# Performance work log

Measured on AMD Instinct MI355X. Metric: run time of the kernel, lower is better.

Reference implementation:

```python
"""Two-layer hybrid streaming-encoder trunk with sandwich RMSNorm.

Layer 0 (even): forgetting attention (FoX) heads and multi-scale causal pooling
(PoolFormer style) channel groups run in parallel. One combined input projection
feeds both, their outputs are concatenated and go through one output projection.
Layer 1 (odd): Griffin recurrent block (GeLU gate branch, width-4 causal depthwise
conv, RG-LRU linear recurrence). Every layer is followed by a SwiGLU FFN. Each
sub-layer computes x <- x + RMSNorm_post(f(RMSNorm_pre(x))).

Inputs: x (BATCH, SEQ, D_MODEL) float32 plus per-layer parameters (stacked over
layers of the same kind). Output: (BATCH, SEQ, D_MODEL).
All mixers are frame-causal, which implies chunk-causality for CHUNK = 64.
"""
import jax, jax.numpy as jnp
from jax import lax

D_MODEL = 1024
BATCH = 4
SEQ = 8192
DEPTH = 2

Q_BLOCK = 128
FOX_HEADS = 8
FOX_HEAD_DIM = 64
FOX_WIDTH = FOX_HEADS * FOX_HEAD_DIM
POOL_WINDOWS = (2, 4, 8, 16)
POOL_GROUPS = len(POOL_WINDOWS)
POOL_WIDTH = D_MODEL - FOX_WIDTH
POOL_GROUP_DIM = POOL_WIDTH // POOL_GROUPS
EVEN_IN_WIDTH = 3 * FOX_WIDTH + FOX_HEADS + POOL_WIDTH
LRU_WIDTH = D_MODEL
LRU_HEADS = 4
LRU_HEAD_DIM = LRU_WIDTH // LRU_HEADS
CONV_WIDTH = 4
LRU_C = 8.0
D_FF = -(-8 * D_MODEL // (3 * 256)) * 256
RMS_EPS = 1e-6


def rmsnorm(x, g):
    xf = x.astype(jnp.float32)
    y = xf * lax.rsqrt(jnp.mean(xf * xf, axis=-1, keepdims=True) + RMS_EPS)
    return (y * g.astype(jnp.float32)).astype(x.dtype)


def swiglu(h, w_gate, w_up, w_down):
    return (jax.nn.silu(h @ w_gate) * (h @ w_up)) @ w_down


def forgetting_attention(q, k, v, log_f):
    """q,k,v: (B,S,H,Dh); log_f: (B,S,H) float32. Returns (B,S,H*Dh).
    logit[t,s] = q_t.k_s/sqrt(Dh) + c_t - c_s, c = cumsum(log f), s <= t."""
    B, S, H, Dh = q.shape
    n_blk = S // Q_BLOCK
    scale = Dh ** -0.5
    c = jnp.cumsum(log_f, axis=1).transpose(0, 2, 1)
    q_blocks = q.reshape(B, n_blk, Q_BLOCK, H, Dh).transpose(1, 0, 3, 2, 4)
    c_blocks = c.reshape(B, H, n_blk, Q_BLOCK).transpose(2, 0, 1, 3)
    k_pos = jnp.arange(S, dtype=jnp.int32)

    def one_block(args):
        qb, cb, i = args
        s = jnp.einsum('bhqd,bshd->bhqs', qb, k, preferred_element_type=jnp.float32)
        s = s * scale + cb[..., None] - c[:, :, None, :]
        q_pos = i * Q_BLOCK + jnp.arange(Q_BLOCK, dtype=jnp.int32)
        mask = k_pos[None, :] <= q_pos[:, None]
        s = jnp.where(mask, s, -jnp.inf)
        p = jax.nn.softmax(s, axis=-1)
        return jnp.einsum('bhqs,bshd->bqhd', p.astype(v.dtype), v)

    out = lax.map(one_block, (q_blocks, c_blocks, jnp.arange(n_blk, dtype=jnp.int32)))
    return out.transpose(1, 0, 2, 3, 4).reshape(B, S, H * Dh)


def multiscale_pool(u, pool_w, pool_scale):
    """u: (B,S,POOL_WIDTH). Group g: trailing mean over POOL_WINDOWS[g] frames
    (cumulative-sum form, count excludes padding) minus the token, then a
    per-group linear map and a per-channel scale."""
    B, S, _ = u.shape
    uf = u.astype(jnp.float32).reshape(B, S, POOL_GROUPS, POOL_GROUP_DIM)
    cs = jnp.cumsum(uf, axis=1)
    t1 = jnp.arange(1, S + 1, dtype=jnp.float32)
    pooled = []
    for g, w in enumerate(POOL_WINDOWS):
        cg = cs[:, :, g]
        lagged = jnp.pad(cg, ((0, 0), (w, 0), (0, 0)))[:, :S]
        mean = (cg - lagged) / jnp.minimum(t1, float(w))[None, :, None]
        pooled.append(mean - uf[:, :, g])
    pooled = jnp.stack(pooled, axis=2)
    mixed = jnp.einsum('bsgd,gde->bsge', pooled, pool_w.astype(jnp.float32))
    return (mixed.reshape(B, S, POOL_WIDTH) * pool_scale.astype(jnp.float32)).astype(u.dtype)


def even_mixer(h, w_in, b_f, pool_w, pool_scale, w_out):
    B, S, _ = h.shape
    proj = h @ w_in
    q, k, v, f_logit, u = jnp.split(
        proj, [FOX_WIDTH, 2 * FOX_WIDTH, 3 * FOX_WIDTH, 3 * FOX_WIDTH + FOX_HEADS], axis=-1)
    q = q.reshape(B, S, FOX_HEADS, FOX_HEAD_DIM)
    k = k.reshape(B, S, FOX_HEADS, FOX_HEAD_DIM)
    v = v.reshape(B, S, FOX_HEADS, FOX_HEAD_DIM)
    log_f = jax.nn.log_sigmoid(f_logit.astype(jnp.float32) + b_f.astype(jnp.float32))
    attn = forgetting_attention(q, k, v, log_f)
    pool = multiscale_pool(u, pool_w, pool_scale)
    return jnp.concatenate([attn, pool.astype(attn.dtype)], axis=-1) @ w_out


def causal_depthwise_conv(x, conv_w, conv_b):
    """x: (B,S,C); conv_w: (CONV_WIDTH,C); left-padded so output t sees t-3..t."""
    C = x.shape[-1]
    y = lax.conv_general_dilated(
        x, conv_w[:, None, :], window_strides=(1,), padding=[(CONV_WIDTH - 1, 0)],
        dimension_numbers=('NWC', 'WIO', 'NWC'), feature_group_count=C)
    return y + conv_b


def rg_lru(x, w_a, b_a, w_x, b_x, lam):
    """x: (B,S,W). h_t = a_t h_{t-1} + sqrt(1-a_t^2) (i_t x_t), a_t = sigmoid(lam)^(c r_t)."""
    B, S, W = x.shape
    xf = x.astype(jnp.float32)
    xh = xf.reshape(B, S, LRU_HEADS, LRU_HEAD_DIM)
    r = jax.nn.sigmoid(jnp.einsum('bshd,hde->bshe', xh, w_a.astype(jnp.float32)).reshape(B, S, W)
                       + b_a.astype(jnp.float32))
    i = jax.nn.sigmoid(jnp.einsum('bshd,hde->bshe', xh, w_x.astype(jnp.float32)).reshape(B, S, W)
                       + b_x.astype(jnp.float32))
    log_a = -LRU_C * r * jax.nn.softplus(-lam.astype(jnp.float32))
    a = jnp.exp(log_a)
    b = jnp.sqrt(-jnp.expm1(2.0 * log_a)) * (i * xf)

    def combine(c1, c2):
        a1, b1 = c1
        a2, b2 = c2
        return a1 * a2, a2 * b1 + b2

    _, hs = lax.associative_scan(combine, (a, b), axis=1)
    return hs.astype(x.dtype)


def odd_mixer(h, w_in, conv_w, conv_b, w_a, b_a, w_x, b_x, lam, w_out):
    proj = h @ w_in
    gate, xr = jnp.split(proj, 2, axis=-1)
    xr = causal_depthwise_conv(xr, conv_w, conv_b)
    y = rg_lru(xr, w_a, b_a, w_x, b_x, lam)
    return (jax.nn.gelu(gate) * y) @ w_out


def setup_inputs(seed: int = 0) -> dict:
    key = jax.random.key(seed)
    ks = jax.random.split(key, 32)
    f32 = jnp.float32
    ne = (DEPTH + 1) // 2
    no = DEPTH // 2

    def nrm(k, shape, scale):
        return jax.random.normal(k, shape, f32) * scale

    def gain(k, shape):
        return 1.0 + 0.05 * jax.random.normal(k, shape, f32)

    u = jax.random.uniform(ks[24], (no, LRU_WIDTH), f32, minval=0.9, maxval=0.999)
    s = u ** (1.0 / LRU_C)
    lam = jnp.log(s) - jnp.log1p(-s)
    return {
        "x": jax.random.normal(ks[0], (BATCH, SEQ, D_MODEL), f32),
        "mix_pre_g": gain(ks[1], (DEPTH, D_MODEL)),
        "mix_post_g": gain(ks[2], (DEPTH, D_MODEL)),
        "ffn_pre_g": gain(ks[3], (DEPTH, D_MODEL)),
        "ffn_post_g": gain(ks[4], (DEPTH, D_MODEL)),
        "ffn_w_gate": nrm(ks[5], (DEPTH, D_MODEL, D_FF), D_MODEL ** -0.5),
        "ffn_w_up": nrm(ks[6], (DEPTH, D_MODEL, D_FF), D_MODEL ** -0.5),
        "ffn_w_down": nrm(ks[7], (DEPTH, D_FF, D_MODEL), D_FF ** -0.5),
        "ev_w_in": nrm(ks[8], (ne, D_MODEL, EVEN_IN_WIDTH), D_MODEL ** -0.5),
        "ev_b_f": jax.random.uniform(ks[9], (ne, FOX_HEADS), f32, minval=1.0, maxval=6.0),
        "ev_pool_w": nrm(ks[10], (ne, POOL_GROUPS, POOL_GROUP_DIM, POOL_GROUP_DIM), POOL_GROUP_DIM ** -0.5),
        "ev_pool_scale": 1.0 + 0.1 * jax.random.normal(ks[11], (ne, POOL_WIDTH), f32),
        "ev_w_out": nrm(ks[12], (ne, D_MODEL, D_MODEL), D_MODEL ** -0.5),
        "od_w_in": nrm(ks[13], (no, D_MODEL, 2 * LRU_WIDTH), D_MODEL ** -0.5),
        "od_conv_w": nrm(ks[14], (no, CONV_WIDTH, LRU_WIDTH), CONV_WIDTH ** -0.5),
        "od_conv_b": nrm(ks[15], (no, LRU_WIDTH), 0.01),
        "od_w_a": nrm(ks[16], (no, LRU_HEADS, LRU_HEAD_DIM, LRU_HEAD_DIM), LRU_HEAD_DIM ** -0.5),
        "od_b_a": nrm(ks[17], (no, LRU_WIDTH), 0.01),
        "od_w_x": nrm(ks[18], (no, LRU_HEADS, LRU_HEAD_DIM, LRU_HEAD_DIM), LRU_HEAD_DIM ** -0.5),
        "od_b_x": nrm(ks[19], (no, LRU_WIDTH), 0.01),
        "od_lam": lam,
        "od_w_out": nrm(ks[20], (no, LRU_WIDTH, D_MODEL), LRU_WIDTH ** -0.5),
    }


def reference(x, mix_pre_g, mix_post_g, ffn_pre_g, ffn_post_g, ffn_w_gate, ffn_w_up, ffn_w_down,
              ev_w_in, ev_b_f, ev_pool_w, ev_pool_scale, ev_w_out,
              od_w_in, od_conv_w, od_conv_b, od_w_a, od_b_a, od_w_x, od_b_x, od_lam, od_w_out):
    for layer in range(DEPTH):
        h = rmsnorm(x, mix_pre_g[layer])
        if layer % 2 == 0:
            e = layer // 2
            m = even_mixer(h, ev_w_in[e], ev_b_f[e], ev_pool_w[e], ev_pool_scale[e], ev_w_out[e])
        else:
            o = layer // 2
            m = odd_mixer(h, od_w_in[o], od_conv_w[o], od_conv_b[o], od_w_a[o], od_b_a[o],
                          od_w_x[o], od_b_x[o], od_lam[o], od_w_out[o])
        x = x + rmsnorm(m, mix_post_g[layer])
        h = rmsnorm(x, ffn_pre_g[layer])
        x = x + rmsnorm(swiglu(h, ffn_w_gate[layer], ffn_w_up[layer], ffn_w_down[layer]), ffn_post_g[layer])
    return x
```

## Files before the change

### kernel.hip

```cpp
#include <hip/hip_runtime.h>
#include <hip/hip_cooperative_groups.h>
#include <cstdio>
#include <cstdint>
#include <cmath>
namespace cg = cooperative_groups;
namespace pg8 {
#define PG8_LAS __attribute__((address_space(3)))
typedef unsigned short bf16_t;
typedef short bf16x8 __attribute__((ext_vector_type(8)));
typedef float f32x4 __attribute__((ext_vector_type(4)));
typedef unsigned u32x4 __attribute__((ext_vector_type(4)));
constexpr int BM = 256, BK = 64, HALF = 128, HTB = HALF * BK * 2  , STAGE_BYTES = 8 * HTB, NXCD = 8, WGM = 8;

__host__ __device__ __forceinline__ int lds_byte(int r, int c) { const int st = (r >> 4) * 2 + (c >> 5), rr = r & 15, cc = c & 31, ob = rr * 64 + cc * 2; return st * 1024 + (ob ^ (((ob >> 9) & 1) << 5)); }
__host__ __device__ __forceinline__ void stage_rc(int b, int& R, int& C) { const int st = b / 1024, sb = b % 1024, swz = sb ^ (((sb >> 9) & 1) << 5); R = (st >> 1) * 16 + swz / 64; C = (st & 1) * 32 + (swz % 64) / 2; }
__host__ __device__ __forceinline__ int perm32(int rho) { const int n = rho >> 4, i = rho & 15; return 8 * (i >> 2) + 4 * n + (i & 3); }

struct Unit { int pm, pn; };
struct Gemm { const bf16_t* A; const bf16_t* Bt; int M, N, K; };

struct StaticOrder {
    int nM, nN, nwg, G, c;
    __host__ __device__ void init(int M, int N, int G_, int c_) { nM = M / BM; nN = N / BM; nwg = nM * nN; G = G_; c = c_; }
    __host__ __device__ bool next(int i, Unit& u) const {
// ... 249 lines not shown
        bf16_t* base = H + u.pn * 128 + wc * 32 + 8 * fq; const int row0 = u.pm * 256 + wr * 64 + fr;
        for (int rep_e = 0; rep_e <= PROBE_DUP_EPI; ++rep_e) { asm volatile("" ::: "memory");
#pragma unroll
        for (int ai = 0; ai < 2; ++ai)
#pragma unroll
            for (int m = 0; m < 4; ++m) { bf16_t* rowp = base + (size_t)(row0 + ai * 128 + m * 16) * DFF; const float rs = RS(row0 + ai * 128 + m * 16);
                float o[8];
#pragma unroll
                for (int n = 0; n < 2; ++n)
#pragma unroll
                    for (int i = 0; i < 4; ++i) { const float g = acc[ai][0][m][n][i] * rs, up = acc[ai][1][m][n][i] * rs; o[n * 4 + i] = g * fast_sigmoid(g) * up; }
                u32x4 w; w.x = pk2(o[0], o[1]); w.y = pk2(o[2], o[3]); w.z = pk2(o[4], o[5]); w.w = pk2(o[6], o[7]);
                *(u32x4*)rowp = w; }
        }
    }
};
template <bool RSL> struct EpiOddIn {
    static constexpr bool PERM = true, AFTER_DRAIN = false;
    bf16_t* G; bf16_t* XR; RowScale<RSL> RS;
    __device__ __forceinline__ void operator()(const f32x4 (&acc)[2][2][4][2], const Unit& u, int wr, int wc, int fr, int fq) const {
        const bool isg = u.pn < 4;
        bf16_t* base = (isg ? G : XR) + (u.pn & 3) * 256 + wc * 32 + 8 * fq; const int row0 = u.pm * 256 + wr * 64 + fr;
#pragma unroll
        for (int ai = 0; ai < 2; ++ai)
#pragma unroll
            for (int m = 0; m < 4; ++m) { bf16_t* rowp = base + (size_t)(row0 + ai * 128 + m * 16) * 1024; const float rs = RS(row0 + ai * 128 + m * 16);
#pragma unroll
                for (int bj = 0; bj < 2; ++bj) { f32x4 v0 = acc[ai][bj][m][0] * rs, v1 = acc[ai][bj][m][1] * rs;
                    if (isg) {
#pragma unroll
                        for (int i = 0; i < 4; ++i) { v0[i] = gelu_tanh(v0[i]); v1[i] = gelu_tanh(v1[i]); } }
                    u32x4 w; w.x = pk2(v0[0], v0[1]); w.y = pk2(v0[2], v0[3]); w.z = pk2(v1[0], v1[1]); w.w = pk2(v1[2], v1[3]);
                    *(u32x4*)(rowp + bj * 128) = w; } }
    }
};
struct EpiGates {
    static constexpr bool PERM = true, AFTER_DRAIN = false;
    const bf16_t* XC; const float* b_a; const float* b_x; const float* LU; bf16_t* LA; bf16_t* BV;
    __device__ __forceinline__ void operator()(const f32x4 (&acc)[2][2][4][2], const Unit& u, int wr, int wc, int fr, int fq) const {
        asm volatile("" : "+v"(fr), "+v"(fq));
        const int h = u.pm >> 7, j = u.pn & 1, cl = j * 128 + wc * 32 + 8 * fq, c = h * 256 + cl;
        const int t0 = (u.pm & 127) * 256 + wr * 64 + fr;
        f32x4 ba[2], bx[2], lu[2]; u32x4 xw[2][4];
#pragma unroll
        for (int n = 0; n < 2; ++n) { ba[n] = *(const f32x4*)(b_a + c + 4 * n); bx[n] = *(const f32x4*)(b_x + c + 4 * n); lu[n] = *(const f32x4*)(LU + c + 4 * n); }
#pragma unroll
        for (int ai = 0; ai < 2; ++ai)
#pragma unroll
            for (int m = 0; m < 4; ++m) xw[ai][m] = *(const u32x4*)(XC + ((size_t)h * T + t0 + ai * 128 + m * 16) * 256 + cl);
#pragma unroll
        for (int ai = 0; ai < 2; ++ai)
#pragma unroll
            for (int m = 0; m < 4; ++m) { const int t = t0 + ai * 128 + m * 16; const u32x4 x = xw[ai][m];
                const float xc[8] = {bf_lo(x.x), bf_hi(x.x), bf_lo(x.y), bf_hi(x.y), bf_lo(x.z), bf_hi(x.z), bf_lo(x.w), bf_hi(x.w)};
                float lv[8], x2v[8], gx[8], bv[8];
#pragma unroll
                for (int i = 0; i < 8; ++i) { const int n = i >> 2, e = i & 3; const float rp = acc[ai][0][m][n][e] + ba[n][e], ip = acc[ai][1][m][n][e] + bx[n][e];
                    const float r = fast_sigmoid(rp), ig = fast_sigmoid(ip); const float la = r * lu[n][e];
                    lv[i] = la * LOG2E; x2v[i] = 2.f * la; gx[i] = ig * xc[i]; }
                bool bigl = false;
#pragma unroll
                for (int i = 0; i < 8; ++i) bigl |= (x2v[i] <= -0.25f);
                const bool big = __any(bigl);
#pragma unroll
                for (int i = 0; i < 8; ++i) { const float x2 = x2v[i];
                    float om = -x2 * (1.f + x2 * (0.5f + x2 * (0.16666667f + x2 * (0.041666668f + x2 * (0.008333334f + x2 * 0.0013888889f)))));
                    if (big) { const float dr = 1.f - __expf(x2); om = x2 > -0.25f ? om : dr; }
                    bv[i] = __builtin_amdgcn_sqrtf(fmaxf(om, 0.f)) * gx[i]; }
                u32x4 lw; lw.x = pk2(lv[0], lv[1]); lw.y = pk2(lv[2], lv[3]); lw.z = pk2(lv[4], lv[5]); lw.w = pk2(lv[6], lv[7]);
                u32x4 w; w.x = pk2(bv[0], bv[1]); w.y = pk2(bv[2], bv[3]); w.z = pk2(bv[4], bv[5]); w.w = pk2(bv[6], bv[7]);
                *(u32x4*)(LA + (size_t)t * 1024 + c) = lw; *(u32x4*)(BV + (size_t)t * 1024 + c) = w; }
    }
};
struct GatesOrder {
    int G, c;
    __device__ bool next(int i, Unit& u) const { const long L = (long)i * G + c; if (L >= 1024) return false; const int l = (int)L; u.pm = l >> 1; u.pn = 2 * (u.pm >> 7) + (l & 1); return true; }
    __device__ __forceinline__ void a_ready(const Unit&) const {}
    __device__ __forceinline__ void done(const Unit&) const {}
};
__device__ __forceinline__ void tr_item(const float* __restrict__ W, int ld, int k0, int c0, bf16_t* __restrict__ WT, int Kd, int drow0, LAS float* scr, int lane, const float* __restrict__ gk = nullptr) {
    const int r8 = lane >> 3, ch = lane & 7;
    f32x4 v[8];
#pragma unroll
    for (int i = 0; i < 8; ++i) v[i] = *(const f32x4*)(W + (size_t)(k0 + r8 + 8 * i) * ld + c0 + 4 * ch);
    if (gk) {
#pragma unroll
        for (int i = 0; i < 8; ++i) v[i] = v[i] * gk[k0 + r8 + 8 * i]; }
#pragma unroll
    for (int i = 0; i < 8; ++i) { LAS float* d = scr + (r8 + 8 * i) * 33 + 4 * ch; d[0] = v[i][0]; d[1] = v[i][1]; d[2] = v[i][2]; d[3] = v[i][3]; }
    asm volatile("s_waitcnt lgkmcnt(0)" ::: "memory");
    const int c = lane & 7;
#pragma unroll
    for (int j = 0; j < 4; ++j) { const int n = (lane >> 3) + 8 * j; const LAS float* s = scr + (8 * c) * 33 + n;
        u32x4 o; o.x = pk2(s[0 * 33], s[1 * 33]); o.y = pk2(s[2 * 33], s[3 * 33]); o.z = pk2(s[4 * 33], s[5 * 33]); o.w = pk2(s[6 * 33], s[7 * 33]);
        *(u32x4*)(WT + (size_t)(drow0 + n) * Kd + k0 + 8 * c) = o; }
    asm volatile("s_waitcnt lgkmcnt(0)" ::: "memory");
}
__device__ __forceinline__ void phase0(const Args& a, unsigned char* lds, int tid, int lane, int wave) {
    unsigned char* ws = a.ws;
    LAS float* scr = (LAS float*)lds + wave * 4096;
    const int gw = blockIdx.x * 8 + wave, NGW = gridDim.x * 8;
    constexpr int NITEMS = 768 + 512 + 5632 + 2816 + 1024 + 256 + 512;
    for (int it = gw; it < NITEMS; it += NGW) {
        int r = it;
        if (r < 768) { const int kb = r / 48, nb = r % 48; tr_item(a.in[I_EV_WIN], EV_IN, 64 * kb, 32 * nb, (bf16_t*)(ws + WS_WIN0), 1024, 32 * nb, scr, lane, a.in[I_MIX_PRE]); continue; } r -= 768;
        if (r < 512) { const int kb = r / 32, nb = r % 32; tr_item(a.in[I_EV_WOUT], 1024, 64 * kb, 32 * nb, (bf16_t*)(ws + WS_WOUT0), 1024, 32 * nb, scr, lane); continue; } r -= 512;
        if (r < 5632) { const int which = r / 1408; r %= 1408; const int l = which >> 1, up = which & 1, kb = r / 88, nb = r % 88, c0 = 32 * nb;
            const float* src = (up ? a.in[I_WUP] : a.in[I_WGATE]) + (size_t)l * 1024 * DFF; bf16_t* dst = (bf16_t*)(ws + (l ? WS_WGU1 : WS_WGU0));
            tr_item(src, DFF, 64 * kb, c0, dst, 1024, 256 * (c0 >> 7) + 128 * up + (c0 & 127), scr, lane, a.in[I_FFN_PRE] + l * 1024); continue; } r -= 5632;
        if (r < 2816) { const int l = r / 1408; r %= 1408; const int kb = r / 32, nb = r % 32;
            tr_item(a.in[I_WDOWN] + (size_t)l * DFF * 1024, 1024, 64 * kb, 32 * nb, (bf16_t*)(ws + (l ? WS_WD1 : WS_WD0)), DFF, 32 * nb, scr, lane); continue; } r -= 2816;
        if (r < 1024) { const int kb = r / 64, nb = r % 64; tr_item(a.in[I_OD_WIN], 2048, 64 * kb, 32 * nb, (bf16_t*)(ws + WS_WIN1), 1024, 32 * nb, scr, lane, a.in[I_MIX_PRE] + 1024); continue; } r -= 1024;
        if (r < 256) { const int which = r / 128; r %= 128; const int h = r / 32; r %= 32; const int kb = r / 8, nb = r % 8, c0 = 32 * nb;
            const float* src = (which ? a.in[I_OD_WX] : a.in[I_OD_WA]) + (size_t)h * 65536;
            tr_item(src, 256, 64 * kb, c0, (bf16_t*)(ws + WS_WAX), 256, 512 * h + 256 * (c0 >> 7) + 128 * which + (c0 & 127), scr, lane); continue; } r -= 256;
        { const int kb = r / 32, nb = r % 32; tr_item(a.in[I_OD_WOUT], 1024, 64 * kb, 32 * nb, (bf16_t*)(ws + WS_WOUT1), 1024, 32 * nb, scr, lane); }
    }
    for (int u = blockIdx.x; u < 256; u += gridDim.x) {
        const int g = u >> 6, k0 = (u & 63) * 16;
        float* As = (float*)lds; float* Wp = As + 16 * 128;
        __syncthreads();
        { const int row = tid >> 5, c4 = tid & 31; ((f32x4*)As)[tid] = *(const f32x4*)(a.in[I_EV_WIN] + (size_t)(k0 + row) * EV_IN + 1544 + g * 128 + c4 * 4); }
        for (int i = tid; i < 128 * 32; i += 512) ((f32x4*)Wp)[i] = *(const f32x4*)(a.in[I_EV_POOLW] + (size_t)g * 16384 + i * 4);
        __syncthreads();
        const int e = tid & 127, kq = tid >> 7;
        float acc[4] = {0.f, 0.f, 0.f, 0.f};
        for (int d = 0; d < 128; d += 4) {
            const float w0 = Wp[(d + 0) * 128 + e], w1 = Wp[(d + 1) * 128 + e], w2 = Wp[(d + 2) * 128 + e], w3 = Wp[(d + 3) * 128 + e];
#pragma unroll
            for (int i = 0; i < 4; ++i) { const f32x4 av = *(const f32x4*)(As + (kq * 4 + i) * 128 + d); acc[i] += av[0] * w0 + av[1] * w1 + av[2] * w2 + av[3] * w3; }
        }
        const float sc = a.in[I_EV_POOLS][g * 128 + e];
#pragma unroll
        for (int i = 0; i < 4; ++i) acc[i] *= sc * a.in[I_MIX_PRE][k0 + kq * 4 + i];
        u32x2 w; w.x = pk2(acc[0], acc[1]); w.y = pk2(acc[2], acc[3]);
        *(u32x2*)((bf16_t*)(ws + WS_WIN0) + (size_t)(1536 + g * 128 + e) * 1024 + k0 + kq * 4) = w;
    }
    if (blockIdx.x == gridDim.x - 1) for (int c = tid; c < 1024; c += 512) ((float*)(ws + WS_LU))[c] = -8.f * softplus_f(-a.in[I_OD_LAM][c]);
    __syncthreads();
    float* wf = (float*)lds;
    for (int i = tid; i < 8192; i += 512) { const int hd = i & 7, k = i >> 3; wf[hd * 1024 + k] = a.in[I_EV_WIN][(size_t)k * EV_IN + 1536 + hd]; }
    __syncthreads();
    f32x4 g4[4];
#pragma unroll
    for (int j = 0; j < 4; ++j) g4[j] = *(const f32x4*)(a.in[I_MIX_PRE] + 256 * j + 4 * lane);
    const float bfl = a.in[I_EV_BF][lane & 7];
    bf16_t* XN = (bf16_t*)(ws + WS_XN); float* LOGF = (float*)(ws + WS_LOGF);
    f32x4 vn[4];
    if (gw < T) {
#pragma unroll
        for (int j = 0; j < 4; ++j) vn[j] = *(const f32x4*)(a.in[I_X] + (size_t)gw * 1024 + 4 * lane + 256 * j); }
    for (int row = gw; row < T; row += NGW) {
        f32x4 v[4]; float ss = 0.f;
#pragma unroll
        for (int j = 0; j < 4; ++j) { v[j] = vn[j]; ss += (v[j][0] * v[j][0] + v[j][1] * v[j][1]) + (v[j][2] * v[j][2] + v[j][3] * v[j][3]); }
        if (row + NGW < T) {
#pragma unroll
            for (int j = 0; j < 4; ++j) vn[j] = *(const f32x4*)(a.in[I_X] + (size_t)(row + NGW) * 1024 + 4 * lane + 256 * j); }
        const float rstd = 1.f / sqrtf(wave_sum(ss) * (1.f / 1024.f) + RMS_EPS);
        bf16_t* xo = XN + (size_t)row * 1024 + 4 * lane;
#pragma unroll
        for (int j = 0; j < 4; ++j) { u32x2 w; w.x = pk2(v[j][0], v[j][1]); w.y = pk2(v[j][2], v[j][3]); *(u32x2*)(xo + 256 * j) = w; v[j] = v[j] * rstd * g4[j]; }
        if (lane == 0) ((float*)(ws + WS_RS))[row] = rstd;
        float d[8];
#pragma unroll
        for (int hd = 0; hd < 8; ++hd) { float s = 0.f;
#pragma unroll
            for (int j = 0; j < 4; ++j) { const f32x4 w = *(const f32x4*)(wf + hd * 1024 + 256 * j + 4 * lane); s += (v[j][0] * w[0] + v[j][1] * w[1]) + (v[j][2] * w[2] + v[j][3] * w[3]); }
            d[hd] = s; }
        float e1 = 0.f;
#pragma unroll
        for (int hd = 0; hd < 8; ++hd) { const float tsum = wave_sum(d[hd]); if ((lane & 7) == hd) e1 = tsum; }
        if (lane < 8) { const float z = e1 + bfl; LOGF[(size_t)row * 8 + lane] = fminf(z, 0.f) - log1pf(__expf(-fabsf(z))); }
    }
}
__device__ __forceinline__ void cumsum_phase(const Args& a, unsigned char* lds, int tid, int lane, int wave) {
    float* sm = (float*)lds;
    const float* LOGF = (const float*)(a.ws + WS_LOGF); float* C2 = (float*)(a.ws + WS_C2);
    for (int bh = blockIdx.x; bh < 32; bh += gridDim.x) {
        const int b = bh >> 3, hd = bh & 7;
        float v[16]; float tot = 0.f;
#pragma unroll
        for (int i = 0; i < 16; ++i) { v[i] = LOGF[((size_t)b * SEQ + tid * 16 + i) * 8 + hd]; tot += v[i]; v[i] = tot; }
        float inc = tot;
#pragma unroll
        for (int o = 1; o < 64; o <<= 1) { const float t = __shfl_up(inc, o); if (lane >= o) inc += t; }
        __syncthreads();
        if (lane == 63) sm[wave] = inc;
        __syncthreads();
        float base = 0.f;
        for (int w = 0; w < wave; ++w) base += sm[w];
        const float excl = base + inc - tot;
        float* o = C2 + (size_t)bh * SEQ + tid * 16;
        u32x2* kc = (u32x2*)(a.ws + WS_KC) + (size_t)bh * SEQ + tid * 16;
#pragma unroll
        for (int i = 0; i < 16; ++i) { const float c = (excl + v[i]) * LOG2E; o[i] = c;
            const unsigned hi = pk2(c, 0.f) & 0xffffu; const float r1 = c - bf_lo(hi); const unsigned mid = pk2(r1, 0.f) & 0xffffu; const float r2 = r1 - bf_lo(mid); const unsigned lo = pk2(r2, 0.f) & 0xffffu;
            u32x2 w; w.x = hi | (mid << 16); w.y = lo; kc[i] = w; }
    }
    __syncthreads();
}
__device__ __forceinline__ void pool_phase(const Args& a, int tid) {
    const bf16_t* __restrict__ U = (const bf16_t*)(a.ws + WS_QKVU) + (size_t)3 * T * 512; bf16_t* __restrict__ CAT = (bf16_t*)(a.ws + WS_CAT);
    const int ch = tid & 63, ts = tid >> 6, g = ch >> 4, w = 2 << g;
    for (int u = blockIdx.x; u < T / 128; u += gridDim.x) {
        const int t0 = u * 128 + ts * 16, pos0 = t0 & (SEQ - 1);
        const bf16_t* up = U + (size_t)t0 * 512 + ch * 8;
        float s[8];
#pragma unroll
        for (int i = 0; i < 8; ++i) s[i] = 0.f;
        for (int j = 1; j <= w; ++j) if (pos0 - j >= 0) { const u32x4 x = *(const u32x4*)(up - (long)j * 512);
            s[0] += bf_lo(x.x); s[1] += bf_hi(x.x); s[2] += bf_lo(x.y); s[3] += bf_hi(x.y); s[4] += bf_lo(x.z); s[5] += bf_hi(x.z); s[6] += bf_lo(x.w); s[7] += bf_hi(x.w); }
        for (int i = 0; i < 16; ++i) {
            const int pos = pos0 + i;
            const u32x4 x = *(const u32x4*)(up + (size_t)i * 512);
            const float c[8] = {bf_lo(x.x), bf_hi(x.x), bf_lo(x.y), bf_hi(x.y), bf_lo(x.z), bf_hi(x.z), bf_lo(x.w), bf_hi(x.w)};
#pragma unroll
            for (int k = 0; k < 8; ++k) s[k] += c[k];
            if (pos >= w) { const u32x4 y = *(const u32x4*)(up + (long)(i - w) * 512);
                s[0] -= bf_lo(y.x); s[1] -= bf_hi(y.x); s[2] -= bf_lo(y.y); s[3] -= bf_hi(y.y); s[4] -= bf_lo(y.z); s[5] -= bf_hi(y.z); s[6] -= bf_lo(y.w); s[7] -= bf_hi(y.w); }
            const float inv = 1.f / (float)(pos + 1 < w ? pos + 1 : w);
            u32x4 o; o.x = pk2(s[0] * inv - c[0], s[1] * inv - c[1]); o.y = pk2(s[2] * inv - c[2], s[3] * inv - c[3]); o.z = pk2(s[4] * inv - c[4], s[5] * inv - c[5]); o.w = pk2(s[6] * inv - c[6], s[7] * inv - c[7]);
            *(u32x4*)(CAT + (size_t)(t0 + i) * 1024 + 512 + ch * 8) = o;
        }
    }
}
__device__ __forceinline__ bf16x8 pack8(const f32x16& S, int o) {
    u32x4 w; w.x = pk2(S[o], S[o + 1]); w.y = pk2(S[o + 2], S[o + 3]); w.z = pk2(S[o + 4], S[o + 5]); w.w = pk2(S[o + 6], S[o + 7]);
    return __builtin_bit_cast(bf16x8, w);
}
typedef short s16x4 __attribute__((ext_vector_type(4)));
__device__ __forceinline__ s16x4 vtr(const unsigned char* p) { return __builtin_bit_cast(s16x4, __builtin_amdgcn_ds_read_tr16_b64_v4i16((LAS s16x4*)p)); }
__device__ __forceinline__ void attn_unit(unsigned char* lds, const bf16_t* __restrict__ Qg, const bf16_t* __restrict__ Kg, const bf16_t* __restrict__ Vg, const float* __restrict__ Cg,
                                          const u32x2* __restrict__ KCg, const unsigned* kmaxp, bf16_t* __restrict__ CAT, int b, int h, int qb, int tid, int lane, int wave) {
    constexpr int KS = 144, TB = 64 * KS, VS = 192, VTB = 64 * VS; constexpr float ATT_THR = 12.f;
    unsigned char* Kb = lds; unsigned char* Vb = lds + 3 * TB; u32x2* KCb = (u32x2*)(lds + 3 * TB + 3 * VTB);
    const int r32 = lane & 31, hh = lane >> 5;
    const size_t rowbase = (size_t)b * SEQ;
    const int q0 = qb * 256 + wave * 32, NT = 4 * (qb + 1);
    bf16x8 qf[4];
    { const bf16_t* qp = Qg + (rowbase + q0 + r32) * 512 + h * 64 + hh * 8;
#pragma unroll
      for (int ks = 0; ks < 4; ++ks) qf[ks] = *(const bf16x8*)(qp + ks * 16); }
    const float cq = Cg[(size_t)(b * 8 + h) * SEQ + q0 + r32];
    const unsigned qa_w = hh ? 0u : 0xBF80BF80u, qa_w2 = hh ? 0u : 0x0000BF80u, kmask = hh ? 0u : 0xffffffffu;
    const bf16x8 qaug = __builtin_bit_cast(bf16x8, (u32x4){qa_w, qa_w2, 0u, 0u});
    float ql1 = 0.f;
#pragma unroll
    for (int ks = 0; ks < 4; ++ks) { const u32x4 w = __builtin_bit_cast(u32x4, qf[ks]);
#pragma unroll
        for (int i = 0; i < 4; ++i) { const float lo = bf_lo(w[i]), hi = bf_hi(w[i]); ql1 += lo * lo + hi * hi; } }
    ql1 += __shfl_xor(ql1, 32);
#pragma unroll
    for (int o = 1; o < 32; o <<= 1) ql1 = fmaxf(ql1, __shfl_xor(ql1, o));
    float* red = (float*)(lds + 3 * TB + 3 * VTB + 2048);
    if (lane == 0) red[wave] = ql1;
    __syncthreads();
    float qmx = red[0];
#pragma unroll
    for (int w = 1; w < 8; ++w) qmx = fmaxf(qmx, red[w]);
    const float qkb = sqrtf(qmx * 2.f * __uint_as_float(__hip_atomic_load(kmaxp, __ATOMIC_RELAXED, __HIP_MEMORY_SCOPE_AGENT))) * 1.03f;
    int t_begin;
    { const float* cseq = Cg + (size_t)(b * 8 + h) * SEQ; const float cfirst = cseq[256 * qb];
      const unsigned long long b0 = __ballot((lane < NT) && ((64 * lane + 63 >= 256 * qb) || (cfirst - cseq[64 * lane + 63] + qkb >= -140.f)));
      if (b0 != 0ull) t_begin = __builtin_ctzll(b0);
      else { const int tt = lane + 64; const unsigned long long b1 = __ballot((tt < NT) && ((64 * tt + 63 >= 256 * qb) || (cfirst - cseq[64 * tt + 63] + qkb >= -140.f))); t_begin = 64 + __builtin_ctzll(b1); }
      t_begin = __builtin_amdgcn_readfirstlane(t_begin); }
    const bf16_t* ksrc = Kg + (rowbase + (tid >> 3)) * 512 + h * 64 + (tid & 7) * 8;
    const bf16_t* vsrc = Vg + (rowbase + (tid >> 3)) * 512 + h * 64 + (tid & 7) * 8;
    const u32x2* csrc = KCg + (size_t)(b * 8 + h) * SEQ;
    const int kdst = (tid >> 3) * KS + (tid & 7) * 16;
    const int vdst = (tid >> 3) * VS + (tid & 7) * 16;
    const int vtr_off = (4 * hh + ((lane & 15) >> 2)) * VS + (16 * ((lane >> 4) & 1) + 4 * (lane & 3)) * 2;
    u32x4 kreg, vreg; u32x2 creg = (u32x2){0u, 0u};
#define ATT_LOAD(tt) do { kreg = *(const u32x4*)(ksrc + (size_t)(tt) * 64 * 512); vreg = *(const u32x4*)(vsrc + (size_t)(tt) * 64 * 512); if (tid < 64) creg = csrc[(tt) * 64 + tid]; } while (0)
#define ATT_STAGE(buf) do { *(u32x4*)(Kb + (buf) * TB + kdst) = kreg; *(u32x4*)(Vb + (buf) * VTB + vdst) = vreg; \
        if (tid < 64) KCb[(buf) * 64 + tid] = creg; } while (0)
    ATT_LOAD(t_begin); ATT_STAGE(0);
    if (t_begin + 1 < NT) { ATT_LOAD(t_begin + 1); ATT_STAGE(1); }
    __syncthreads();
    bf16x8 kf[8]; u32x2 c0w, c1w;
#define ATT_KFETCH(slot) do { const unsigned char* kb_ = Kb + (slot) * TB + r32 * KS + hh * 16; \
        _Pragma("unroll") for (int ks = 0; ks < 4; ++ks) { kf[2 * ks] = *(const bf16x8*)(kb_ + ks * 32); kf[2 * ks + 1] = *(const bf16x8*)(kb_ + 32 * KS + ks * 32); } \
        c0w = KCb[(slot) * 64 + r32]; c1w = KCb[(slot) * 64 + 32 + r32]; } while (0)
    ATT_KFETCH(0);
    f32x16 O0, O1, cinit;
#pragma unroll
    for (int r = 0; r < 16; ++r) { O0[r] = 0.f; O1[r] = 0.f; cinit[r] = cq; }
    float mref = 0.f, l = 0.f;
    int s_cur = 0, s_nxt = 1, s_nn = 2;
    for (int t = t_begin; t < NT; ++t) {
        const int cur = s_cur;
        if (t + 2 < NT) ATT_LOAD(t + 2);
        if (64 * t <= q0 + 31) {
            const bf16x8 ka0 = __builtin_bit_cast(bf16x8, (u32x4){c0w.x & kmask, c0w.y & kmask, 0u, 0u}), ka1 = __builtin_bit_cast(bf16x8, (u32x4){c1w.x & kmask, c1w.y & kmask, 0u, 0u});
            __builtin_amdgcn_s_setprio(1);
            f32x16 S0 = __builtin_amdgcn_mfma_f32_32x32x16_bf16(ka0, qaug, cinit, 0, 0, 0), S1 = __builtin_amdgcn_mfma_f32_32x32x16_bf16(ka1, qaug, cinit, 0, 0, 0);
#pragma unroll
            for (int ks = 0; ks < 4; ++ks) { S0 = __builtin_amdgcn_mfma_f32_32x32x16_bf16(kf[2 * ks], qf[ks], S0, 0, 0, 0); S1 = __builtin_amdgcn_mfma_f32_32x32x16_bf16(kf[2 * ks + 1], qf[ks], S1, 0, 0, 0); }
            __builtin_amdgcn_s_setprio(0);
            if (t + 1 < NT && 64 * (t + 1) <= q0 + 31) ATT_KFETCH(s_nxt);
            if (64 * t + 63 > q0) { const int qg = q0 + r32;
#pragma unroll
                for (int r = 0; r < 16; ++r) { const int kv = 64 * t + (r & 3) + 8 * (r >> 2) + 4 * hh; if (kv > qg) S0[r] = -INFINITY; if (kv + 32 > qg) S1[r] = -INFINITY; } }
            float mx = fmaxf(fmaxf(S0[0], S1[0]), S0[1]);
#pragma unroll
            for (int r = 1; r < 16; ++r) mx = fmaxf(fmaxf(mx, S1[r]), r + 1 < 16 ? S0[r + 1] : S1[r]);
            mx = fmaxf(mx, __shfl_xor(mx, 32));
            if (__builtin_expect(__any(mx > ATT_THR), 0)) {
                const float dl = fmaxf(mx, 0.f), f = __builtin_amdgcn_exp2f(-dl); mref += dl; l *= f;
#pragma unroll
                for (int r = 0; r < 16; ++r) { S0[r] -= dl; S1[r] -= dl; O0[r] *= f; O1[r] *= f; cinit[r] = cq - mref; }
            }
            float ps = 0.f;
#pragma unroll
            for (int r = 0; r < 16; ++r) { S0[r] = __builtin_amdgcn_exp2f(S0[r]); S1[r] = __builtin_amdgcn_exp2f(S1[r]); ps += S0[r] + S1[r]; }
            l += ps;
            bf16x8 pf[4]; pf[0] = pack8(S0, 0); pf[1] = pack8(S0, 8); pf[2] = pack8(S1, 0); pf[3] = pack8(S1, 8);
            const unsigned char* vb = Vb + cur * VTB + vtr_off;
            __builtin_amdgcn_s_setprio(1);
#pragma unroll
            for (int kk = 0; kk < 4; ++kk) {
                const s16x4 l0 = vtr(vb + (16 * kk) * VS), h0 = vtr(vb + (16 * kk + 8) * VS), l1 = vtr(vb + (16 * kk) * VS + 64), h1 = vtr(vb + (16 * kk + 8) * VS + 64);
                const bf16x8 v0 = (bf16x8){l0[0], l0[1], l0[2], l0[3], h0[0], h0[1], h0[2], h0[3]}, v1 = (bf16x8){l1[0], l1[1], l1[2], l1[3], h1[0], h1[1], h1[2], h1[3]};
                O0 = __builtin_amdgcn_mfma_f32_32x32x16_bf16(v0, pf[kk], O0, 0, 0, 0); O1 = __builtin_amdgcn_mfma_f32_32x32x16_bf16(v1, pf[kk], O1, 0, 0, 0); }
            __builtin_amdgcn_s_setprio(0);
        }
        if (t + 2 < NT) ATT_STAGE(s_nn);
        __syncthreads();
        { const int tmp_ = s_cur; s_cur = s_nxt; s_nxt = s_nn; s_nn = tmp_; }
    }
#undef ATT_STAGE
#undef ATT_LOAD
#undef ATT_KFETCH
    const float inv = 1.f / (l + __shfl_xor(l, 32));
    bf16_t* op = CAT + (rowbase + q0 + r32) * 1024 + h * 64 + 4 * hh;
#pragma unroll
    for (int g = 0; g < 4; ++g) {
        u32x2 w0, w1; w0.x = pk2(O0[4 * g] * inv, O0[4 * g + 1] * inv); w0.y = pk2(O0[4 * g + 2] * inv, O0[4 * g + 3] * inv);
        w1.x = pk2(O1[4 * g] * inv, O1[4 * g + 1] * inv); w1.y = pk2(O1[4 * g + 2] * inv, O1[4 * g + 3] * inv);
        *(u32x2*)(op + 8 * g) = w0; *(u32x2*)(op + 32 + 8 * g) = w1; }
}
__device__ __forceinline__ void attn_phase(const Args& a, unsigned char* lds, int tid, int lane, int wave) {
    const bf16_t* Q = (const bf16_t*)(a.ws + WS_QKVU); const bf16_t* K = Q + (size_t)T * 512; const bf16_t* V = K + (size_t)T * 512;
    const float* C2 = (const float*)(a.ws + WS_C2); bf16_t* CAT = (bf16_t*)(a.ws + WS_CAT);
    unsigned* ctl = (unsigned*)(a.ws + WS_CTL2);
    volatile int* tk = (volatile int*)(lds + 131072 + 1024);
    const int own = (int)(__builtin_amdgcn_s_getreg((3 << 11) | 20) & 7u);
    for (int qi = 0; qi < 8; ++qi) {
        const int q = (own + qi) & 7;
        for (;;) {
            __syncthreads();
            if (wave == 0 && lane == 0) *tk = (int)__hip_atomic_fetch_add(ctl + 64 * (1 + q), 1u, __ATOMIC_RELAXED, __HIP_MEMORY_SCOPE_AGENT);
            __syncthreads();
            const int ticket = *tk;
            if (ticket >= 128) break;
            const int qb = 31 - (ticket >> 2), bh = 4 * q + (ticket & 3);
            attn_unit(lds, Q, K, V, C2, (const u32x2*)(a.ws + WS_KC), ctl + bh, CAT, bh >> 3, bh & 7, qb, tid, lane, wave);
        }
    }
}
template <bool XIN_F32, bool LAST>
__device__ __forceinline__ void ew_phase(const bf16_t* __restrict__ Mb, const float* __restrict__ xin32, const bf16_t* __restrict__ XBin, bf16_t* __restrict__ XBout, float* __restrict__ xout32,
                                         const float* __restrict__ gpost, float* __restrict__ RS, int lane, int wave) {
    const int gw = blockIdx.x * 8 + wave, NGW = gridDim.x * 8;
    f32x4 gp[4];
#pragma unroll
    for (int j = 0; j < 4; ++j) gp[j] = *(const f32x4*)(gpost + 256 * j + 4 * lane);
    for (int row0 = gw; row0 < T; row0 += 4 * NGW) {
        u32x2 mw[4][4]; u32x2 xw[4][4]; f32x4 xf[XIN_F32 ? 4 : 1][4];
#pragma unroll
        for (int k = 0; k < 4; ++k) { const int row = row0 + k * NGW; if (row < T) { const size_t off = (size_t)row * 1024 + 4 * lane;
#pragma unroll
            for (int j = 0; j < 4; ++j) { mw[k][j] = *(const u32x2*)(Mb + off + 256 * j);
                if (XIN_F32) xf[XIN_F32 ? k : 0][j] = *(const f32x4*)(xin32 + off + 256 * j); else xw[k][j] = *(const u32x2*)(XBin + off + 256 * j); } } }
#pragma unroll
        for (int k = 0; k < 4; ++k) { const int row = row0 + k * NGW; if (row < T) { const size_t off = (size_t)row * 1024 + 4 * lane;
            f32x4 mv[4], xv[4]; float ss = 0.f;
#pragma unroll
            for (int j = 0; j < 4; ++j) { mv[j] = (f32x4){bf_lo(mw[k][j].x), bf_hi(mw[k][j].x), bf_lo(mw[k][j].y), bf_hi(mw[k][j].y)};
                if (XIN_F32) xv[j] = xf[XIN_F32 ? k : 0][j]; else xv[j] = (f32x4){bf_lo(xw[k][j].x), bf_hi(xw[k][j].x), bf_lo(xw[k][j].y), bf_hi(xw[k][j].y)};
                ss += (mv[j][0] * mv[j][0] + mv[j][1] * mv[j][1]) + (mv[j][2] * mv[j][2] + mv[j][3] * mv[j][3]); }
            const float rstd = 1.f / sqrtf(wave_sum(ss) * (1.f / 1024.f) + RMS_EPS);
            float s2 = 0.f;
#pragma unroll
            for (int j = 0; j < 4; ++j) { xv[j] = xv[j] + mv[j] * rstd * gp[j];
                if (LAST) *(f32x4*)(xout32 + off + 256 * j) = xv[j];
                else { u32x2 w; w.x = pk2(xv[j][0], xv[j][1]); w.y = pk2(xv[j][2], xv[j][3]); *(u32x2*)(XBout + off + 256 * j) = w;
                    const f32x4 q = (f32x4){bf_lo(w.x), bf_hi(w.x), bf_lo(w.y), bf_hi(w.y)};
                    s2 += (q[0] * q[0] + q[1] * q[1]) + (q[2] * q[2] + q[3] * q[3]); } }
            if (!LAST) { const float r2 = 1.f / sqrtf(wave_sum(s2) * (1.f / 1024.f) + RMS_EPS); if (lane == 0) RS[row] = r2; } } }
    }
}
__device__ __forceinline__ void conv_phase(const Args& a, int tid) {
    const bf16_t* __restrict__ XR = (const bf16_t*)(a.ws + WS_XR); bf16_t* __restrict__ XC = (bf16_t*)(a.ws + WS_XC);
    const int ch = tid & 127, tq = tid >> 7, c = ch * 8;
    float w[4][8], bb[8];
#pragma unroll
    for (int i = 0; i < 8; ++i) { bb[i] = a.in[I_OD_CONVB][c + i];
#pragma unroll
        for (int j = 0; j < 4; ++j) w[j][i] = a.in[I_OD_CONVW][j * 1024 + c + i]; }
    for (int u = blockIdx.x; u < T / 128; u += gridDim.x) {
        const int t0 = u * 128 + tq * 32, pos0 = t0 & (SEQ - 1);
        float x3[8], x2[8], x1[8];
#define LDROW(dst, tt, ok) do { u32x4 x_ = (u32x4){0u, 0u, 0u, 0u}; if (ok) x_ = *(const u32x4*)(XR + (size_t)(tt) * 1024 + c); \
            dst[0] = bf_lo(x_.x); dst[1] = bf_hi(x_.x); dst[2] = bf_lo(x_.y); dst[3] = bf_hi(x_.y); dst[4] = bf_lo(x_.z); dst[5] = bf_hi(x_.z); dst[6] = bf_lo(x_.w); dst[7] = bf_hi(x_.w); } while (0)
        LDROW(x3, t0 - 3, pos0 >= 3); LDROW(x2, t0 - 2, pos0 >= 2); LDROW(x1, t0 - 1, pos0 >= 1);
        for (int i = 0; i < 32; ++i) {
            const int t = t0 + i; float x0[8]; LDROW(x0, t, true);
            float o[8];
#pragma unroll
            for (int k = 0; k < 8; ++k) { o[k] = bb[k] + w[0][k] * x3[k] + w[1][k] * x2[k] + w[2][k] * x1[k] + w[3][k] * x0[k]; x3[k] = x2[k]; x2[k] = x1[k]; x1[k] = x0[k]; }
            u32x4 ow; ow.x = pk2(o[0], o[1]); ow.y = pk2(o[2], o[3]); ow.z = pk2(o[4], o[5]); ow.w = pk2(o[6], o[7]);
            *(u32x4*)(XC + ((size_t)(c >> 8) * T + t) * 256 + (c & 255)) = ow;
        }
#undef LDROW
    }
}
#define SCAN_LD2(A, B, i0) do { _Pragma("unroll") for (int i_ = 0; i_ < 16; ++i_) { A[i_] = *(const unsigned*)(ap + (size_t)((i0) + i_) * 1024); B[i_] = *(const unsigned*)(bp + (size_t)((i0) + i_) * 1024); } } while (0)
#define SCAN_LD3(A, B, Gv, i0) do { _Pragma("unroll") for (int i_ = 0; i_ < 16; ++i_) { A[i_] = *(const unsigned*)(ap + (size_t)((i0) + i_) * 1024); B[i_] = *(const unsigned*)(bp + (size_t)((i0) + i_) * 1024); \
        Gv[i_] = *(const unsigned*)(gp + (size_t)((i0) + i_) * 1024); } } while (0)
__device__ __forceinline__ void scan1_phase(const Args& a, int tid) {
    const bf16_t* __restrict__ LA = (const bf16_t*)(a.ws + WS_A32); const bf16_t* __restrict__ BV = (const bf16_t*)(a.ws + WS_BV);
    float* __restrict__ SP = (float*)(a.ws + WS_SP); float* __restrict__ SH = (float*)(a.ws + WS_SH);
    for (int u = blockIdx.x; u < 256; u += gridDim.x) {
        const size_t t0 = (size_t)(u >> 6) * SEQ + (u & 63) * 128;
        float h0 = 0.f, h1 = 0.f, l0 = 0.f, l1 = 0.f;
        const bf16_t* ap = LA + t0 * 1024 + 2 * tid; const bf16_t* bp = BV + t0 * 1024 + 2 * tid;
        unsigned A0[16], B0[16], A1[16], B1[16];
#define SCAN1_COMP(A, B) do { _Pragma("unroll") for (int i_ = 0; i_ < 16; ++i_) { const unsigned aw = A[i_], bw = B[i_]; \
            h0 = __builtin_amdgcn_exp2f(bf_lo(aw)) * h0 + bf_lo(bw); h1 = __builtin_amdgcn_exp2f(bf_hi(aw)) * h1 + bf_hi(bw); l0 += bf_lo(aw); l1 += bf_hi(aw); } } while (0)
        SCAN_LD2(A0, B0, 0);
#pragma unroll
        for (int g = 0; g < 8; g += 2) {
            SCAN_LD2(A1, B1, (g + 1) * 16);
            SCAN1_COMP(A0, B0);
            if (g + 2 < 8) SCAN_LD2(A0, B0, (g + 2) * 16);
            SCAN1_COMP(A1, B1);
        }
#undef SCAN1_COMP
        *(f32x2*)(SP + (size_t)u * 1024 + 2 * tid) = (f32x2){__builtin_amdgcn_exp2f(l0), __builtin_amdgcn_exp2f(l1)}; *(f32x2*)(SH + (size_t)u * 1024 + 2 * tid) = (f32x2){h0, h1};
    }
}
__device__ __forceinline__ void scan2_phase(const Args& a, int tid) {
    const bf16_t* __restrict__ LA = (const bf16_t*)(a.ws + WS_A32); const bf16_t* __restrict__ BV = (const bf16_t*)(a.ws + WS_BV); const bf16_t* __restrict__ Gb = (const bf16_t*)(a.ws + WS_G);
    const float* __restrict__ SP = (const float*)(a.ws + WS_SP); const float* __restrict__ SH = (const float*)(a.ws + WS_SH); bf16_t* __restrict__ YG = (bf16_t*)(a.ws + WS_YG);
    for (int u = blockIdx.x; u < 256; u += gridDim.x) {
        const int b = u >> 6, ck = u & 63; const size_t t0 = (size_t)b * SEQ + ck * 128;
        const bf16_t* ap = LA + t0 * 1024 + 2 * tid; const bf16_t* bp = BV + t0 * 1024 + 2 * tid; const bf16_t* gp = Gb + t0 * 1024 + 2 * tid; bf16_t* yp = YG + t0 * 1024 + 2 * tid;
        unsigned A0[16], B0[16], G0[16], A1[16], B1[16], G1[16];
        SCAN_LD3(A0, B0, G0, 0);
        float h0 = 0.f, h1 = 0.f;
#pragma unroll 8
        for (int c = 0; c < ck; ++c) { const f32x2 p = *(const f32x2*)(SP + (size_t)(b * 64 + c) * 1024 + 2 * tid), s = *(const f32x2*)(SH + (size_t)(b * 64 + c) * 1024 + 2 * tid);
            h0 = p[0] * h0 + s[0]; h1 = p[1] * h1 + s[1]; }
#define SCAN2_COMP(A, B, Gv, i0) do { _Pragma("unroll") for (int i_ = 0; i_ < 16; ++i_) { const unsigned aw = A[i_], bw = B[i_], gwd = Gv[i_]; \
            h0 = __builtin_amdgcn_exp2f(bf_lo(aw)) * h0 + bf_lo(bw); h1 = __builtin_amdgcn_exp2f(bf_hi(aw)) * h1 + bf_hi(bw); \
            *(unsigned*)(yp + (size_t)((i0) + i_) * 1024) = pk2(h0 * bf_lo(gwd), h1 * bf_hi(gwd)); } } while (0)
#pragma unroll
        for (int g = 0; g < 8; g += 2) {
            SCAN_LD3(A1, B1, G1, (g + 1) * 16);
            SCAN2_COMP(A0, B0, G0, g * 16);
            if (g + 2 < 8) SCAN_LD3(A0, B0, G0, (g + 2) * 16);
            SCAN2_COMP(A1, B1, G1, (g + 1) * 16);
        }
#undef SCAN2_COMP
    }
}
#undef SCAN_LD2
#undef SCAN_LD3
__device__ __forceinline__ void grid_bar(unsigned* cnt, unsigned target, int wave_s) {
    asm volatile("s_waitcnt vmcnt(0) lgkmcnt(0)" ::: "memory");
    __syncthreads();
    if (wave_s == 0) {
        if (__builtin_amdgcn_mbcnt_hi(~0u, __builtin_amdgcn_mbcnt_lo(~0u, 0u)) == 0u) {
            __builtin_amdgcn_fence(__ATOMIC_RELEASE, "agent");
            asm volatile("s_waitcnt vmcnt(0)" ::: "memory");
            __hip_atomic_fetch_add(cnt, 1u, __ATOMIC_RELAXED, __HIP_MEMORY_SCOPE_AGENT);
            while (__hip_atomic_load(cnt, __ATOMIC_RELAXED, __HIP_MEMORY_SCOPE_AGENT) < target) __builtin_amdgcn_s_sleep(2);
        }
        __builtin_amdgcn_fence(__ATOMIC_ACQUIRE, "agent");
        asm volatile("s_waitcnt vmcnt(0)" ::: "memory");
    }
    __syncthreads();
}
#define RLX_AGENT __ATOMIC_RELAXED, __HIP_MEMORY_SCOPE_AGENT
#define XB_TMO      128
#define XB_XCNT(j)  (256  + 64 * (j))
#define XB_XSUB(j)  (1280 + 64 * (j))
#define XB_XGEN(j)  (2304 + 64 * (j))
#define XB_TOP      3328
#define XB_TOPGEN   3392
#define XCD_BAR_WORDS 3456
#define XB_SPIN_CAP (1u << 18)

__device__ __forceinline__ unsigned xb_ld(unsigned* p)              { return __hip_atomic_load(p, __ATOMIC_RELAXED, __HIP_MEMORY_SCOPE_AGENT); }
__device__ __forceinline__ unsigned xb_add(unsigned* p, unsigned v) { return __hip_atomic_fetch_add(p, v, __ATOMIC_RELAXED, __HIP_MEMORY_SCOPE_AGENT); }
__device__ __forceinline__ unsigned xb_xcc_id() { return (unsigned)__builtin_amdgcn_s_getreg((3 << 11) | 20) & 0xFu; }
#define XB_SPIN(cond, bar) do { unsigned _sp = 0; while (cond) { __builtin_amdgcn_s_sleep(1); \
    if ((++_sp & 255u) == 0u) { if (xb_ld(&(bar)[XB_TMO])) break; if (_sp > XB_SPIN_CAP) { atomicAdd(&(bar)[XB_TMO], 1u); break; } } } } while (0)

struct XcdBarrier {
    unsigned* bar; unsigned x;
    volatile LAS unsigned* st;
// ... 126 lines not shown
```

Measured before the change: 2.041 ms.

## Use nontemporal loads/stores for streaming data and simplify attention K/V pipeline to double-buffering

Marks several streaming global accesses (weight transpose reads, input x reads, mixer output reads, final output stores, conv input, scan gate loads) as nontemporal so they do not displace reusable data in cache. Separately, the attention unit drops from a triple-buffered LDS K/V pipeline with register-prefetched K fragments to a double-buffered scheme with K fragments read from LDS inside the MFMA loop. This lowers LDS footprint and register pressure but shortens prefetch distance and puts LDS reads on the MFMA critical path.

```diff
diff --git a/kernel.hip b/kernel.hip
--- a/kernel.hip
+++ b/kernel.hip
@@ -355,7 +355,7 @@
     const int r8 = lane >> 3, ch = lane & 7;
     f32x4 v[8];
 #pragma unroll
-    for (int i = 0; i < 8; ++i) v[i] = *(const f32x4*)(W + (size_t)(k0 + r8 + 8 * i) * ld + c0 + 4 * ch);
+    for (int i = 0; i < 8; ++i) v[i] = __builtin_nontemporal_load((const f32x4*)(W + (size_t)(k0 + r8 + 8 * i) * ld + c0 + 4 * ch));
     if (gk) {
 #pragma unroll
         for (int i = 0; i < 8; ++i) v[i] = v[i] * gk[k0 + r8 + 8 * i]; }
@@ -422,14 +422,14 @@
     f32x4 vn[4];
     if (gw < T) {
 #pragma unroll
-        for (int j = 0; j < 4; ++j) vn[j] = *(const f32x4*)(a.in[I_X] + (size_t)gw * 1024 + 4 * lane + 256 * j); }
+        for (int j = 0; j < 4; ++j) vn[j] = __builtin_nontemporal_load((const f32x4*)(a.in[I_X] + (size_t)gw * 1024 + 4 * lane + 256 * j)); }
     for (int row = gw; row < T; row += NGW) {
         f32x4 v[4]; float ss = 0.f;
 #pragma unroll
         for (int j = 0; j < 4; ++j) { v[j] = vn[j]; ss += (v[j][0] * v[j][0] + v[j][1] * v[j][1]) + (v[j][2] * v[j][2] + v[j][3] * v[j][3]); }
         if (row + NGW < T) {
 #pragma unroll
-            for (int j = 0; j < 4; ++j) vn[j] = *(const f32x4*)(a.in[I_X] + (size_t)(row + NGW) * 1024 + 4 * lane + 256 * j); }
+            for (int j = 0; j < 4; ++j) vn[j] = __builtin_nontemporal_load((const f32x4*)(a.in[I_X] + (size_t)(row + NGW) * 1024 + 4 * lane + 256 * j)); }
         const float rstd = 1.f / sqrtf(wave_sum(ss) * (1.f / 1024.f) + RMS_EPS);
         bf16_t* xo = XN + (size_t)row * 1024 + 4 * lane;
 #pragma unroll
@@ -507,7 +507,7 @@
 __device__ __forceinline__ void attn_unit(unsigned char* lds, const bf16_t* __restrict__ Qg, const bf16_t* __restrict__ Kg, const bf16_t* __restrict__ Vg, const float* __restrict__ Cg,
                                           const u32x2* __restrict__ KCg, const unsigned* kmaxp, bf16_t* __restrict__ CAT, int b, int h, int qb, int tid, int lane, int wave) {
     constexpr int KS = 144, TB = 64 * KS, VS = 192, VTB = 64 * VS; constexpr float ATT_THR = 12.f;
-    unsigned char* Kb = lds; unsigned char* Vb = lds + 3 * TB; u32x2* KCb = (u32x2*)(lds + 3 * TB + 3 * VTB);
+    unsigned char* Kb = lds; unsigned char* Vb = lds + 2 * TB; u32x2* KCb = (u32x2*)(lds + 2 * TB + 2 * VTB);
     const int r32 = lane & 31, hh = lane >> 5;
     const size_t rowbase = (size_t)b * SEQ;
     const int q0 = qb * 256 + wave * 32, NT = 4 * (qb + 1);
@@ -526,7 +526,7 @@
     ql1 += __shfl_xor(ql1, 32);
 #pragma unroll
     for (int o = 1; o < 32; o <<= 1) ql1 = fmaxf(ql1, __shfl_xor(ql1, o));
-    float* red = (float*)(lds + 3 * TB + 3 * VTB + 2048);
+    float* red = (float*)(lds + 2 * TB + 2 * VTB + 1024);
     if (lane == 0) red[wave] = ql1;
     __syncthreads();
     float qmx = red[0];
@@ -546,33 +546,28 @@
     const int vdst = (tid >> 3) * VS + (tid & 7) * 16;
     const int vtr_off = (4 * hh + ((lane & 15) >> 2)) * VS + (16 * ((lane >> 4) & 1) + 4 * (lane & 3)) * 2;
     u32x4 kreg, vreg; u32x2 creg = (u32x2){0u, 0u};
-#define ATT_LOAD(tt) do { kreg = *(const u32x4*)(ksrc + (size_t)(tt) * 64 * 512); vreg = *(const u32x4*)(vsrc + (size_t)(tt) * 64 * 512); if (tid < 64) creg = csrc[(tt) * 64 + tid]; } while (0)
+    kreg = *(const u32x4*)(ksrc + (size_t)t_begin * 64 * 512); vreg = *(const u32x4*)(vsrc + (size_t)t_begin * 64 * 512); if (tid < 64) creg = csrc[t_begin * 64 + tid];
 #define ATT_STAGE(buf) do { *(u32x4*)(Kb + (buf) * TB + kdst) = kreg; *(u32x4*)(Vb + (buf) * VTB + vdst) = vreg; \
         if (tid < 64) KCb[(buf) * 64 + tid] = creg; } while (0)
-    ATT_LOAD(t_begin); ATT_STAGE(0);
-    if (t_begin + 1 < NT) { ATT_LOAD(t_begin + 1); ATT_STAGE(1); }
-    __syncthreads();
-    bf16x8 kf[8]; u32x2 c0w, c1w;
-#define ATT_KFETCH(slot) do { const unsigned char* kb_ = Kb + (slot) * TB + r32 * KS + hh * 16; \
-        _Pragma("unroll") for (int ks = 0; ks < 4; ++ks) { kf[2 * ks] = *(const bf16x8*)(kb_ + ks * 32); kf[2 * ks + 1] = *(const bf16x8*)(kb_ + 32 * KS + ks * 32); } \
-        c0w = KCb[(slot) * 64 + r32]; c1w = KCb[(slot) * 64 + 32 + r32]; } while (0)
-    ATT_KFETCH(0);
+    ATT_STAGE(t_begin & 1);
+    __syncthreads();
     f32x16 O0, O1, cinit;
 #pragma unroll
     for (int r = 0; r < 16; ++r) { O0[r] = 0.f; O1[r] = 0.f; cinit[r] = cq; }
     float mref = 0.f, l = 0.f;
-    int s_cur = 0, s_nxt = 1, s_nn = 2;
     for (int t = t_begin; t < NT; ++t) {
-        const int cur = s_cur;
-        if (t + 2 < NT) ATT_LOAD(t + 2);
+        const int cur = t & 1;
+        if (t + 1 < NT) { kreg = *(const u32x4*)(ksrc + (size_t)(t + 1) * 64 * 512); vreg = *(const u32x4*)(vsrc + (size_t)(t + 1) * 64 * 512); if (tid < 64) creg = csrc[(t + 1) * 64 + tid]; }
         if (64 * t <= q0 + 31) {
+            const unsigned char* kb = Kb + cur * TB + r32 * KS + hh * 16;
+            const u32x2 c0w = KCb[cur * 64 + r32], c1w = KCb[cur * 64 + 32 + r32];
             const bf16x8 ka0 = __builtin_bit_cast(bf16x8, (u32x4){c0w.x & kmask, c0w.y & kmask, 0u, 0u}), ka1 = __builtin_bit_cast(bf16x8, (u32x4){c1w.x & kmask, c1w.y & kmask, 0u, 0u});
             __builtin_amdgcn_s_setprio(1);
             f32x16 S0 = __builtin_amdgcn_mfma_f32_32x32x16_bf16(ka0, qaug, cinit, 0, 0, 0), S1 = __builtin_amdgcn_mfma_f32_32x32x16_bf16(ka1, qaug, cinit, 0, 0, 0);
 #pragma unroll
-            for (int ks = 0; ks < 4; ++ks) { S0 = __builtin_amdgcn_mfma_f32_32x32x16_bf16(kf[2 * ks], qf[ks], S0, 0, 0, 0); S1 = __builtin_amdgcn_mfma_f32_32x32x16_bf16(kf[2 * ks + 1], qf[ks], S1, 0, 0, 0); }
+            for (int ks = 0; ks < 4; ++ks) { const bf16x8 k0 = *(const bf16x8*)(kb + ks * 32), k1 = *(const bf16x8*)(kb + 32 * KS + ks * 32);
+                S0 = __builtin_amdgcn_mfma_f32_32x32x16_bf16(k0, qf[ks], S0, 0, 0, 0); S1 = __builtin_amdgcn_mfma_f32_32x32x16_bf16(k1, qf[ks], S1, 0, 0, 0); }
             __builtin_amdgcn_s_setprio(0);
-            if (t + 1 < NT && 64 * (t + 1) <= q0 + 31) ATT_KFETCH(s_nxt);
             if (64 * t + 63 > q0) { const int qg = q0 + r32;
 #pragma unroll
                 for (int r = 0; r < 16; ++r) { const int kv = 64 * t + (r & 3) + 8 * (r >> 2) + 4 * hh; if (kv > qg) S0[r] = -INFINITY; if (kv + 32 > qg) S1[r] = -INFINITY; } }
@@ -599,13 +594,10 @@
                 O0 = __builtin_amdgcn_mfma_f32_32x32x16_bf16(v0, pf[kk], O0, 0, 0, 0); O1 = __builtin_amdgcn_mfma_f32_32x32x16_bf16(v1, pf[kk], O1, 0, 0, 0); }
             __builtin_amdgcn_s_setprio(0);
         }
-        if (t + 2 < NT) ATT_STAGE(s_nn);
+        if (t + 1 < NT) ATT_STAGE(cur ^ 1);
         __syncthreads();
-        { const int tmp_ = s_cur; s_cur = s_nxt; s_nxt = s_nn; s_nn = tmp_; }
     }
 #undef ATT_STAGE
-#undef ATT_LOAD
-#undef ATT_KFETCH
     const float inv = 1.f / (l + __shfl_xor(l, 32));
     bf16_t* op = CAT + (rowbase + q0 + r32) * 1024 + h * 64 + 4 * hh;
 #pragma unroll
@@ -645,7 +637,7 @@
 #pragma unroll
         for (int k = 0; k < 4; ++k) { const int row = row0 + k * NGW; if (row < T) { const size_t off = (size_t)row * 1024 + 4 * lane;
 #pragma unroll
-            for (int j = 0; j < 4; ++j) { mw[k][j] = *(const u32x2*)(Mb + off + 256 * j);
+            for (int j = 0; j < 4; ++j) { mw[k][j] = __builtin_nontemporal_load((const u32x2*)(Mb + off + 256 * j));
                 if (XIN_F32) xf[XIN_F32 ? k : 0][j] = *(const f32x4*)(xin32 + off + 256 * j); else xw[k][j] = *(const u32x2*)(XBin + off + 256 * j); } } }
 #pragma unroll
         for (int k = 0; k < 4; ++k) { const int row = row0 + k * NGW; if (row < T) { const size_t off = (size_t)row * 1024 + 4 * lane;
@@ -658,7 +650,7 @@
             float s2 = 0.f;
 #pragma unroll
             for (int j = 0; j < 4; ++j) { xv[j] = xv[j] + mv[j] * rstd * gp[j];
-                if (LAST) *(f32x4*)(xout32 + off + 256 * j) = xv[j];
+                if (LAST) __builtin_nontemporal_store(xv[j], (f32x4*)(xout32 + off + 256 * j));
                 else { u32x2 w; w.x = pk2(xv[j][0], xv[j][1]); w.y = pk2(xv[j][2], xv[j][3]); *(u32x2*)(XBout + off + 256 * j) = w;
                     const f32x4 q = (f32x4){bf_lo(w.x), bf_hi(w.x), bf_lo(w.y), bf_hi(w.y)};
                     s2 += (q[0] * q[0] + q[1] * q[1]) + (q[2] * q[2] + q[3] * q[3]); } }
@@ -676,7 +668,7 @@
     for (int u = blockIdx.x; u < T / 128; u += gridDim.x) {
         const int t0 = u * 128 + tq * 32, pos0 = t0 & (SEQ - 1);
         float x3[8], x2[8], x1[8];
-#define LDROW(dst, tt, ok) do { u32x4 x_ = (u32x4){0u, 0u, 0u, 0u}; if (ok) x_ = *(const u32x4*)(XR + (size_t)(tt) * 1024 + c); \
+#define LDROW(dst, tt, ok) do { u32x4 x_ = (u32x4){0u, 0u, 0u, 0u}; if (ok) x_ = __builtin_nontemporal_load((const u32x4*)(XR + (size_t)(tt) * 1024 + c)); \
             dst[0] = bf_lo(x_.x); dst[1] = bf_hi(x_.x); dst[2] = bf_lo(x_.y); dst[3] = bf_hi(x_.y); dst[4] = bf_lo(x_.z); dst[5] = bf_hi(x_.z); dst[6] = bf_lo(x_.w); dst[7] = bf_hi(x_.w); } while (0)
         LDROW(x3, t0 - 3, pos0 >= 3); LDROW(x2, t0 - 2, pos0 >= 2); LDROW(x1, t0 - 1, pos0 >= 1);
         for (int i = 0; i < 32; ++i) {
@@ -692,7 +684,7 @@
 }
 #define SCAN_LD2(A, B, i0) do { _Pragma("unroll") for (int i_ = 0; i_ < 16; ++i_) { A[i_] = *(const unsigned*)(ap + (size_t)((i0) + i_) * 1024); B[i_] = *(const unsigned*)(bp + (size_t)((i0) + i_) * 1024); } } while (0)
 #define SCAN_LD3(A, B, Gv, i0) do { _Pragma("unroll") for (int i_ = 0; i_ < 16; ++i_) { A[i_] = *(const unsigned*)(ap + (size_t)((i0) + i_) * 1024); B[i_] = *(const unsigned*)(bp + (size_t)((i0) + i_) * 1024); \
-        Gv[i_] = *(const unsigned*)(gp + (size_t)((i0) + i_) * 1024); } } while (0)
+        Gv[i_] = __builtin_nontemporal_load((const unsigned*)(gp + (size_t)((i0) + i_) * 1024)); } } while (0)
 __device__ __forceinline__ void scan1_phase(const Args& a, int tid) {
     const bf16_t* __restrict__ LA = (const bf16_t*)(a.ws + WS_A32); const bf16_t* __restrict__ BV = (const bf16_t*)(a.ws + WS_BV);
     float* __restrict__ SP = (float*)(a.ws + WS_SP); float* __restrict__ SH = (float*)(a.ws + WS_SH);
```

Result: no change. 2.016 ms (-1.2%).
